# Performance work log

Measured on AMD Instinct MI355X. Metric: run time of the kernel, lower is better.

Reference implementation:

```python
"""Hybrid decoder trunk: 4 interleaved layers alternating two causal token mixers.

Layer i (i = 0..DEPTH-1) computes, with sandwich RMSNorm around every sub-layer:
  h = h + 1/2 * post0(SwiGLU_a(pre0(h)))              # macaron half-step FFN (before mixing)
  h = h +       post1(Mixer_{i mod 2}(pre1(h)))        # token mixer
  h = h + 1/2 * post2(SwiGLU_b(pre2(h)))              # macaron half-step FFN (after mixing)
Mixer 0 (even layers): chunked causal gMLP spatial gating, 128-position chunks,
  8 channel groups each with its own masked lower-triangular 128x128 matrix W_s.
Mixer 1 (odd layers): stick-breaking attention, 16 heads x 64, no softmax, no
  positional encoding, strictly causal, swept over 128-query blocks.

Inputs:  x (BATCH, SEQ, D_MODEL) float32 plus per-layer parameters.
Output:  (BATCH, SEQ, D_MODEL) residual stream after DEPTH layers.
"""
import jax, jax.numpy as jnp
from jax import lax

D_MODEL = 1024
BATCH = 32
SEQ = 2048
DEPTH = 4

N_MIXERS = 2
N_A_LAYERS = (DEPTH + 1) // 2
N_B_LAYERS = DEPTH // 2
D_FF = 2816
CHUNK = 128
A_INNER = D_MODEL
A_GROUPS = 8
A_GROUP_DIM = A_INNER // A_GROUPS
B_HEADS = 16
B_HEAD_DIM = D_MODEL // B_HEADS
Q_BLOCK = 128
RMS_EPS = 1e-6
LN_EPS = 1e-5


def rms_norm(x, g):
    xf = x.astype(jnp.float32)
    y = xf * lax.rsqrt(jnp.mean(xf * xf, axis=-1, keepdims=True) + RMS_EPS)
    return (y * g.astype(jnp.float32)).astype(x.dtype)


def layer_norm(x, g):
    xf = x.astype(jnp.float32)
    mu = jnp.mean(xf, axis=-1, keepdims=True)
    var = jnp.mean(jnp.square(xf - mu), axis=-1, keepdims=True)
    return ((xf - mu) * lax.rsqrt(var + LN_EPS) * g.astype(jnp.float32)).astype(x.dtype)


def swiglu(x, w_gate, w_up, w_down):
    return (jax.nn.silu(x @ w_gate) * (x @ w_up)) @ w_down


def chunked_gmlp(x, w_in, ln_g, w_s, b_s, w_out):
    """gMLP spatial gating within causal 128-position chunks.
    x: (B,S,D); w_in: (D, 2*A_INNER); ln_g: (A_INNER,); w_s: (G,C,C); b_s: (G,C); w_out: (A_INNER,D)."""
    bsz, seq, _ = x.shape
    h = jax.nn.gelu(x @ w_in, approximate=False)
    u, v = jnp.split(h, 2, axis=-1)
    v = layer_norm(v, ln_g)
    v = v.reshape(bsz, seq // CHUNK, CHUNK, A_GROUPS, A_GROUP_DIM)
    causal = jnp.tril(jnp.ones((CHUNK, CHUNK), dtype=bool))
    w = jnp.where(causal[None], w_s, 0.0).astype(v.dtype)
    bias = jnp.swapaxes(b_s, 0, 1)[None, None, :, :, None].astype(v.dtype)
    v = jnp.einsum('gts,bcsgd->bctgd', w, v) + bias
    y = u * v.reshape(bsz, seq, A_INNER)
    return y @ w_out


def stick_breaking_attention(x, w_qkv, w_o):
    """A[t,s] = sigmoid(z_ts) * prod_{s<j<t} (1 - sigmoid(z_tj)), s < t, in log space.
    x: (B,S,D); w_qkv: (D, 3*D) single combined q/k/v projection; w_o: (D,D)."""
    bsz, seq, _ = x.shape
    qkv = (x @ w_qkv).reshape(bsz, seq, 3, B_HEADS, B_HEAD_DIM)
    q = jnp.moveaxis(qkv[:, :, 0], 1, 2)
    k = jnp.moveaxis(qkv[:, :, 1], 1, 2)
    v = jnp.moveaxis(qkv[:, :, 2], 1, 2)
    scale = B_HEAD_DIM ** -0.5
    outs = []
    for blk in range(seq // Q_BLOCK):
        q0 = blk * Q_BLOCK
        kend = q0 + Q_BLOCK
        qb = q[:, :, q0:kend].astype(jnp.float32)
        kb = k[:, :, :kend].astype(jnp.float32)
        vb = v[:, :, :kend]
        z = jnp.einsum('bhqd,bhkd->bhqk', qb, kb) * scale
        t_idx = q0 + jnp.arange(Q_BLOCK)[:, None]
        s_idx = jnp.arange(kend)[None, :]
        strict = s_idx < t_idx
        log_keep = jnp.where(strict, jax.nn.log_sigmoid(-z), 0.0)
        later = lax.cumsum(log_keep, axis=3, reverse=True) - log_keep
        log_a = jax.nn.log_sigmoid(z) + later
        a = jnp.where(strict, jnp.exp(log_a), 0.0)
        outs.append(jnp.einsum('bhqk,bhkd->bhqd', a.astype(vb.dtype), vb))
    o = jnp.concatenate(outs, axis=2)
    o = jnp.moveaxis(o, 1, 2).reshape(bsz, seq, B_HEADS * B_HEAD_DIM)
    return o @ w_o


def setup_inputs(seed: int = 0) -> dict:
    key = jax.random.key(seed)
    ks = jax.random.split(key, 16)
    f32 = jnp.float32

    def dense(k, shape, fan_in):
        return jax.random.normal(k, shape, f32) * (fan_in ** -0.5)

    x = jax.random.normal(ks[0], (BATCH, SEQ, D_MODEL), f32)
    norm_pre = 1.0 + 0.05 * jax.random.normal(ks[1], (DEPTH, 3, D_MODEL), f32)
    norm_post = 1.0 + 0.05 * jax.random.normal(ks[2], (DEPTH, 3, D_MODEL), f32)
    ffn_w_gate = dense(ks[3], (DEPTH, 2, D_MODEL, D_FF), D_MODEL)
    ffn_w_up = dense(ks[4], (DEPTH, 2, D_MODEL, D_FF), D_MODEL)
    ffn_w_down = dense(ks[5], (DEPTH, 2, D_FF, D_MODEL), D_FF)
    a_w_in = dense(ks[6], (N_A_LAYERS, D_MODEL, 2 * A_INNER), D_MODEL)
    a_ln_g = 1.0 + 0.05 * jax.random.normal(ks[7], (N_A_LAYERS, A_INNER), f32)
    a_w_s = dense(ks[8], (N_A_LAYERS, A_GROUPS, CHUNK, CHUNK), CHUNK)
    a_b_s = 1.0 + 0.1 * jax.random.normal(ks[9], (N_A_LAYERS, A_GROUPS, CHUNK), f32)
    a_w_out = dense(ks[10], (N_A_LAYERS, A_INNER, D_MODEL), A_INNER)
    b_w_qkv = dense(ks[11], (N_B_LAYERS, D_MODEL, 3 * D_MODEL), D_MODEL)
    b_w_o = dense(ks[12], (N_B_LAYERS, D_MODEL, D_MODEL), D_MODEL)
    return {"x": x, "norm_pre": norm_pre, "norm_post": norm_post,
            "ffn_w_gate": ffn_w_gate, "ffn_w_up": ffn_w_up, "ffn_w_down": ffn_w_down,
            "a_w_in": a_w_in, "a_ln_g": a_ln_g, "a_w_s": a_w_s, "a_b_s": a_b_s,
            "a_w_out": a_w_out, "b_w_qkv": b_w_qkv, "b_w_o": b_w_o}


def reference(x, norm_pre, norm_post, ffn_w_gate, ffn_w_up, ffn_w_down,
              a_w_in, a_ln_g, a_w_s, a_b_s, a_w_out, b_w_qkv, b_w_o):
    h = x
    for layer in range(DEPTH):
        f = swiglu(rms_norm(h, norm_pre[layer, 0]),
                   ffn_w_gate[layer, 0], ffn_w_up[layer, 0], ffn_w_down[layer, 0])
        h = h + 0.5 * rms_norm(f, norm_post[layer, 0])
        hn = rms_norm(h, norm_pre[layer, 1])
        if layer % N_MIXERS == 0:
            ia = layer // N_MIXERS
            m = chunked_gmlp(hn, a_w_in[ia], a_ln_g[ia], a_w_s[ia], a_b_s[ia], a_w_out[ia])
        else:
            ib = layer // N_MIXERS
            m = stick_breaking_attention(hn, b_w_qkv[ib], b_w_o[ib])
        h = h + rms_norm(m, norm_post[layer, 1])
        f = swiglu(rms_norm(h, norm_pre[layer, 2]),
                   ffn_w_gate[layer, 1], ffn_w_up[layer, 1], ffn_w_down[layer, 1])
        h = h + 0.5 * rms_norm(f, norm_post[layer, 2])
    return h
```

## Files before the change

kernel.hip:

```cpp
#include <hip/hip_runtime.h>
#include <hip/hip_cooperative_groups.h>
#include <cstdio>
#include <cstdint>
namespace cg = cooperative_groups;
namespace pg8 {
#define PG8_LAS __attribute__((address_space(3)))
typedef unsigned short bf16_t;
typedef short bf16x8 __attribute__((ext_vector_type(8)));
typedef float f32x4 __attribute__((ext_vector_type(4)));
typedef unsigned u32x4 __attribute__((ext_vector_type(4)));
constexpr int BM = 256, BK = 64, HALF = 128, HTB = HALF * BK * 2  , STAGE_BYTES = 8 * HTB, NXCD = 8, WGM = 8;

__host__ __device__ __forceinline__ int lds_byte(int r, int c) { const int st = (r >> 4) * 2 + (c >> 5), rr = r & 15, cc = c & 31, ob = rr * 64 + cc * 2; return st * 1024 + (ob ^ (((ob >> 9) & 1) << 5)); }
__host__ __device__ __forceinline__ void stage_rc(int b, int& R, int& C) { const int st = b / 1024, sb = b % 1024, swz = sb ^ (((sb >> 9) & 1) << 5); R = (st >> 1) * 16 + swz / 64; C = (st & 1) * 32 + (swz % 64) / 2; }
__host__ __device__ __forceinline__ int perm32(int rho) { const int n = rho >> 4, i = rho & 15; return 8 * (i >> 2) + 4 * n + (i & 3); }

struct Unit { int pm, pn; };
struct Gemm { const bf16_t* A; const bf16_t* Bt; int M, N, K; };

struct StaticOrder {
    int nM, nN, nwg, G, c, i0 = 0, ni = 1 << 30;
    __host__ __device__ void init(int M, int N, int G_, int c_) { nM = M / BM; nN = N / BM; nwg = nM * nN; G = G_; c = c_; }
    __host__ __device__ bool next(int i, Unit& u) const {
        if (i >= ni) return false;
// ... 204 lines not shown
        if (RS == 2) {
#pragma unroll
            for (int bj = 0; bj < 2; ++bj) { csc[bj][0] = *(const GAS f32x4*)(rs + col0 + bj * 128); csc[bj][1] = *(const GAS f32x4*)(rs + col0 + bj * 128 + 4); }
        }
#pragma unroll
        for (int ai = 0; ai < 2; ++ai)
#pragma unroll
            for (int m = 0; m < 4; ++m) {
                const int row = row0 + ai * 128 + m * 16; bf16_t* rowp = O + (size_t)row * ldc + col0; float rs = 0.f;
                float rsc = 1.f; if (RS == 1) rsc = pre[ai * 4 + m];
#pragma unroll
                for (int bj = 0; bj < 2; ++bj) {
                    f32x4 v0 = acc[ai][bj][m][0], v1 = acc[ai][bj][m][1];
                    if (RS == 1) { v0 = v0 * rsc; v1 = v1 * rsc; }
                    if (RS == 2) { v0 = v0 * csc[bj][0]; v1 = v1 * csc[bj][1]; }
                    if (ACT == 1) { const f32x2 a = gelu_pk((f32x2){v0[0], v0[1]}), b = gelu_pk((f32x2){v0[2], v0[3]}), c = gelu_pk((f32x2){v1[0], v1[1]}), d = gelu_pk((f32x2){v1[2], v1[3]});
                        v0 = (f32x4){a.x, a.y, b.x, b.y}; v1 = (f32x4){c.x, c.y, d.x, d.y}; }
                    v0 = v0 * sc; v1 = v1 * sc;
                    if (STAT == 1) rs += (v0[0] * v0[0] + v0[1] * v0[1]) + (v0[2] * v0[2] + v0[3] * v0[3]) + (v1[0] * v1[0] + v1[1] * v1[1]) + (v1[2] * v1[2] + v1[3] * v1[3]);
                    if (STAT == 2) {
#pragma unroll
                        for (int e = 0; e < 4; ++e) { cs[bj][0][e] += v0[e]; cq[bj][0][e] += v0[e] * v0[e]; cs[bj][1][e] += v1[e]; cq[bj][1][e] += v1[e] * v1[e]; } }
                    u32x4 w; w.x = cvt_pk_bf16(v0[0], v0[1]); w.y = cvt_pk_bf16(v0[2], v0[3]); w.z = cvt_pk_bf16(v1[0], v1[1]); w.w = cvt_pk_bf16(v1[2], v1[3]);
                    *(GAS u32x4*)(rowp + bj * 128) = w; }
                if (STAT == 1) { rs += __shfl_xor(rs, 16); rs += __shfl_xor(rs, 32); if (fq == 0) *(GAS float*)(s1 + (size_t)row * 16 + u.pn * 4 + wc) = rs; }
            }
        if (STAT == 2) {
#pragma unroll
            for (int bj = 0; bj < 2; ++bj)
#pragma unroll
                for (int n = 0; n < 2; ++n)
#pragma unroll
                    for (int e = 0; e < 4; ++e) { float a = cs[bj][n][e], b = cq[bj][n][e];
#pragma unroll
                        for (int o = 1; o < 16; o <<= 1) { a += __shfl_xor(a, o); b += __shfl_xor(b, o); }
                        if (fr == 0) { const size_t slot = (size_t)(col0 + bj * 128 + 4 * n + e) * 8 + u.pm * 2 + wr; *(GAS float*)(s1 + slot) = a; *(GAS float*)(s2 + slot) = b; } }
        }
    }
};

#define LDS_WAIT() asm volatile("s_waitcnt lgkmcnt(0)" ::: "memory")
__device__ __forceinline__ float wave_sum(float v) {
#pragma unroll
    for (int o = 1; o < 64; o <<= 1) v += __shfl_xor(v, o);
    return v;
}
__device__ __forceinline__ float bf_lo(unsigned w) { return __uint_as_float(w << 16); }
__device__ __forceinline__ float bf_hi(unsigned w) { return __uint_as_float(w & 0xffff0000u); }

struct WItem { const float* W; const float* gk; bf16_t* WT; int K, N, drow0, k0, n0; };
__device__ __forceinline__ void item_load(const WItem& I, float (&v)[32], int lane) {
#pragma unroll
    for (int i = 0; i < 32; ++i) { const int kk = 2 * i + (lane >> 5); const float g = I.gk ? I.gk[I.k0 + kk] : 1.0f; v[i] = g * __builtin_nontemporal_load(I.W + (size_t)(I.k0 + kk) * I.N + I.n0 + (lane & 31)); }
}
__device__ __forceinline__ void item_store(const WItem& I, const float (&v)[32], LAS float* scr, int lane) {
#pragma unroll
    for (int i = 0; i < 32; ++i) { const int kk = 2 * i + (lane >> 5); scr[kk * 33 + (lane & 31)] = v[i]; }
    LDS_WAIT(); asm volatile("" ::: "memory");
    const int c = lane & 7;
#pragma unroll
    for (int j = 0; j < 4; ++j) { const int n = (lane >> 3) + 8 * j; const LAS float* s = scr + (8 * c) * 33 + n;
        u32x4 o; o.x = cvt_pk_bf16(s[0 * 33], s[1 * 33]); o.y = cvt_pk_bf16(s[2 * 33], s[3 * 33]); o.z = cvt_pk_bf16(s[4 * 33], s[5 * 33]); o.w = cvt_pk_bf16(s[6 * 33], s[7 * 33]);
        *(GAS u32x4*)(I.WT + (size_t)(I.drow0 + n) * I.K + I.k0 + 8 * c) = o; }
    LDS_WAIT(); asm volatile("" ::: "memory");
}

struct Ptrs {
    const float *x, *norm_pre, *norm_post, *wg, *wu, *wd, *a_win, *a_lng, *a_ws, *a_bs, *a_wout, *b_wqkv, *b_wo;
    float* out; unsigned char* ws;
};

__device__ __forceinline__ float lo_decode(unsigned hi16, int q4) { return __uint_as_float((hi16 << 16) + (unsigned)(q4 << 12)); }
__device__ __forceinline__ unsigned lo_encode(float h, unsigned hi16) {
    int d = (int)(__float_as_uint(h) - (hi16 << 16)); d = (d + 2048) >> 12; d = d > 7 ? 7 : d;
    return (unsigned)d & 0xfu;
}
struct FinStage { f32x4 v[2][2][2]; u32x4 hw[2][2]; unsigned lw[2][2]; u32x4 fw[2][2]; float sp[2]; };
template <bool HIN_F32>
__device__ __forceinline__ void fin_load(FinStage& S, const float* x, const bf16_t* HI, const unsigned char* LO, const bf16_t* f, const float* ss, int row0, int NGW, int lane) {
#pragma unroll
    for (int t = 0; t < 2; ++t) { const int row = row0 + t * NGW;
#pragma unroll
        for (int j = 0; j < 2; ++j) { const int idx = 512 * j + 8 * lane;
            if (HIN_F32) { S.v[t][j][0] = *(const GAS f32x4*)(x + (size_t)row * DM + idx); S.v[t][j][1] = *(const GAS f32x4*)(x + (size_t)row * DM + idx + 4); }
            else { S.hw[t][j] = __builtin_nontemporal_load((const GAS u32x4*)(HI + (size_t)row * DM + idx)); S.lw[t][j] = __builtin_nontemporal_load((const GAS unsigned*)(LO + (size_t)row * (DM / 2) + (idx >> 1))); }
            S.fw[t][j] = __builtin_nontemporal_load((const GAS u32x4*)(f + (size_t)row * DM + idx)); }
        S.sp[t] = *(const GAS float*)(ss + (size_t)row * 16 + (lane & 15)); }
}
template <bool HIN_F32, bool LAST>
__device__ __forceinline__ void fin_compute(FinStage& S, float* out, bf16_t* HI, unsigned char* LO, float* rs, const f32x4 (&gpv)[4], float coef, int row0, int NGW, int lane) {
#pragma unroll
    for (int t = 0; t < 2; ++t) { const int row = row0 + t * NGW; float s2 = 0.f;
        float tot = S.sp[t];
#pragma unroll
        for (int o = 1; o < 16; o <<= 1) tot += __shfl_xor(tot, o);
        const float r = coef * __builtin_amdgcn_rsqf(tot * (1.0f / DM) + RMS_EPS);
#pragma unroll
        for (int j = 0; j < 2; ++j) { const int idx = 512 * j + 8 * lane; float v[8];
            const u32x4 fw = S.fw[t][j];
            if (HIN_F32) {
#pragma unroll
                for (int e = 0; e < 8; ++e) v[e] = S.v[t][j][e >> 2][e & 3];
            } else { const u32x4 hw = S.hw[t][j]; const unsigned lw = S.lw[t][j];
#pragma unroll
                for (int e = 0; e < 8; ++e) { const unsigned w = hw[e >> 1]; v[e] = lo_decode((e & 1) ? (w >> 16) : (w & 0xffffu), (int)(lw << (28 - 4 * e)) >> 28); } }
#pragma unroll
            for (int e = 0; e < 8; ++e) { const unsigned w = fw[e >> 1]; v[e] += ((e & 1) ? bf_hi(w) : bf_lo(w)) * r * gpv[2 * j + (e >> 2)][e & 3]; }
            if (LAST) { *(GAS f32x4*)(out + (size_t)row * DM + idx) = (f32x4){v[0], v[1], v[2], v[3]}; *(GAS f32x4*)(out + (size_t)row * DM + idx + 4) = (f32x4){v[4], v[5], v[6], v[7]}; }
            else { u32x4 hw; hw.x = cvt_pk_bf16(v[0], v[1]); hw.y = cvt_pk_bf16(v[2], v[3]); hw.z = cvt_pk_bf16(v[4], v[5]); hw.w = cvt_pk_bf16(v[6], v[7]);
                unsigned lw = 0u;
#pragma unroll
                for (int e = 0; e < 8; ++e) { const unsigned w = hw[e >> 1]; lw |= lo_encode(v[e], (e & 1) ? (w >> 16) : (w & 0xffffu)) << (4 * e); s2 += v[e] * v[e]; }
                *(GAS u32x4*)(HI + (size_t)row * DM + idx) = hw; __builtin_nontemporal_store(lw, (GAS unsigned*)(LO + (size_t)row * (DM / 2) + (idx >> 1))); } }
        if (!LAST) { const float rn = __builtin_amdgcn_rsqf(wave_sum(s2) * (1.0f / DM) + RMS_EPS); if (lane == 0) *(GAS float*)(rs + row) = rn; } }
}
template <bool HIN_F32, bool LAST>
__device__ __forceinline__ void fin_phase(const float* x, float* out, bf16_t* HI, unsigned char* LO, float* rs, const bf16_t* f, const float* ss, const float* gpost, float coef, int gw, int NGW, int rend, int lane) {
    f32x4 gpv[4];
#pragma unroll
    for (int j = 0; j < 4; ++j) gpv[j] = *(const GAS f32x4*)(gpost + 512 * (j >> 1) + 8 * lane + 4 * (j & 1));
    constexpr int NS = HIN_F32 ? 2 : 3;
    FinStage S[NS];
#pragma unroll
    for (int u = 0; u < NS - 1; ++u) if (gw + 2 * NGW * u < rend) fin_load<HIN_F32>(S[u], x, HI, LO, f, ss, gw + 2 * NGW * u, NGW, lane);
    for (int base = gw; base < rend; base += 2 * NS * NGW) {
#pragma unroll
        for (int u = 0; u < NS; ++u) {
            const int rowc = base + 2 * NGW * u, rowl = rowc + 2 * NGW * (NS - 1);
            if (rowl < rend) fin_load<HIN_F32>(S[(u + NS - 1) % NS], x, HI, LO, f, ss, rowl, NGW, lane);
            if (rowc < rend) fin_compute<HIN_F32, LAST>(S[u], out, HI, LO, rs, gpv, coef, rowc, NGW, lane);
        }
    }
}
__device__ __forceinline__ void x_phase(const float* x, bf16_t* HI, float* rs, int gw, int NGW, int lane) {
    for (int row0 = gw; row0 < TOK; row0 += 4 * NGW) {
        f32x4 v[4][4];
#pragma unroll
        for (int t = 0; t < 4; ++t) { const int row = row0 + t * NGW;
#pragma unroll
            for (int j = 0; j < 4; ++j) v[t][j] = (row < TOK) ? __builtin_nontemporal_load((const GAS f32x4*)(x + (size_t)row * DM + 256 * j + 4 * lane)) : (f32x4){0.f, 0.f, 0.f, 0.f}; }
#pragma unroll
        for (int t = 0; t < 4; ++t) { const int row = row0 + t * NGW; float s2 = 0.f;
            if (row < TOK) {
#pragma unroll
                for (int j = 0; j < 4; ++j) { s2 += (v[t][j][0] * v[t][j][0] + v[t][j][1] * v[t][j][1]) + (v[t][j][2] * v[t][j][2] + v[t][j][3] * v[t][j][3]);
                    u32x2 hw; hw.x = cvt_pk_bf16(v[t][j][0], v[t][j][1]); hw.y = cvt_pk_bf16(v[t][j][2], v[t][j][3]); *(GAS u32x2*)(HI + (size_t)row * DM + 256 * j + 4 * lane) = hw; }
                const float rn = __builtin_amdgcn_rsqf(wave_sum(s2) * (1.0f / DM) + RMS_EPS); if (lane == 0) *(GAS float*)(rs + row) = rn; } }
    }
}
__device__ __forceinline__ WItem witem(const Ptrs& P, int it) {
    bf16_t* WB = (bf16_t*)(P.ws + WS_W);
    constexpr int I_FFN = (DM / 64) * (DFF / 32);
    constexpr int N_FFN = 8 * 3 * I_FFN;
    constexpr int I_AIN = 16 * 64, I_AOUT = 16 * 32, N_A = 2 * (I_AIN + I_AOUT);
    constexpr int I_BQKV = 16 * 96, I_BO = 16 * 32;
    WItem I; I.gk = nullptr;
    if (it < N_FFN) {
        const int q = it / I_FFN, r = it % I_FFN, li = q / 3, which = q % 3;
        bf16_t* base = WB + (size_t)li * W_FFN_STRIDE;
        if (which < 2) {
            const int nblk = DFF / 32, kb = r / nblk, nb = r % nblk, n0 = 32 * nb;
            I.W = (which == 0 ? P.wg : P.wu) + (size_t)li * DM * DFF; I.K = DM; I.N = DFF; I.WT = base + W_GU; I.drow0 = 256 * (n0 >> 7) + 128 * which + (n0 & 127); I.k0 = 64 * kb; I.n0 = n0;
            I.gk = P.norm_pre + (size_t)((li >> 1) * 3 + (li & 1) * 2) * DM;
        } else {
            const int nblk = DM / 32, kb = r / nblk, nb = r % nblk, n0 = 32 * nb;
            I.W = P.wd + (size_t)li * DFF * DM; I.K = DFF; I.N = DM; I.WT = base + W_DN; I.drow0 = n0; I.k0 = 64 * kb; I.n0 = n0;
        }
    } else if (it < N_FFN + N_A) {
        const int i2 = it - N_FFN, la = i2 / (I_AIN + I_AOUT), r = i2 % (I_AIN + I_AOUT);
        bf16_t* base = WB + W_A0 + (size_t)la * W_A_STRIDE;
        if (r < I_AIN) { const int nblk = 64, kb = r / nblk, nb = r % nblk; I.W = P.a_win + (size_t)la * DM * 2 * DM; I.K = DM; I.N = 2 * DM; I.WT = base + W_AIN; I.drow0 = 32 * nb; I.k0 = 64 * kb; I.n0 = 32 * nb; I.gk = P.norm_pre + (size_t)((2 * la) * 3 + 1) * DM; }
        else { const int r2 = r - I_AIN, nblk = 32, kb = r2 / nblk, nb = r2 % nblk; I.W = P.a_wout + (size_t)la * DM * DM; I.K = DM; I.N = DM; I.WT = base + W_AOUT; I.drow0 = 32 * nb; I.k0 = 64 * kb; I.n0 = 32 * nb; }
    } else {
        const int i3 = it - N_FFN - N_A, lb = i3 / (I_BQKV + I_BO), r = i3 % (I_BQKV + I_BO);
        bf16_t* base = WB + W_B0 + (size_t)lb * W_B_STRIDE;
        if (r < I_BQKV) { const int nblk = 96, kb = r / nblk, nb = r % nblk; I.W = P.b_wqkv + (size_t)lb * DM * 3 * DM; I.K = DM; I.N = 3 * DM; I.WT = base + W_BQKV; I.drow0 = 32 * nb; I.k0 = 64 * kb; I.n0 = 32 * nb; I.gk = P.norm_pre + (size_t)((2 * lb + 1) * 3 + 1) * DM; }
        else { const int r2 = r - I_BQKV, nblk = 32, kb = r2 / nblk, nb = r2 % nblk; I.W = P.b_wo + (size_t)lb * DM * DM; I.K = DM; I.N = DM; I.WT = base + W_BO; I.drow0 = 32 * nb; I.k0 = 64 * kb; I.n0 = 32 * nb; }
    }
    return I;
}
__device__ __forceinline__ void prologue_phase(const Ptrs& P, LAS unsigned char* lds, int gw, int NGW, int wave, int lane) {
    LAS float* scr = (LAS float*)(lds + wave * 16384);
    constexpr int NITEMS = 8 * 3 * ((DM / 64) * (DFF / 32)) + 2 * (16 * 64 + 16 * 32) + 2 * (16 * 96 + 16 * 32);
    float va[32], vb[32];
    if (gw < NITEMS) { WItem Ia = witem(P, gw); item_load(Ia, va, lane);
        for (int it = gw; it < NITEMS; it += 2 * NGW) {
            const int i1 = it + NGW, i2 = it + 2 * NGW; WItem Ib = Ia;
            if (i1 < NITEMS) { Ib = witem(P, i1); item_load(Ib, vb, lane); }
            item_store(Ia, va, scr, lane);
            if (i1 < NITEMS) { if (i2 < NITEMS) { Ia = witem(P, i2); item_load(Ia, va, lane); }
                item_store(Ib, vb, scr, lane); }
        } }
    x_phase(P.x, (bf16_t*)(P.ws + WS_HN), (float*)(P.ws + WS_RS), gw, NGW, lane);
}

__device__ __forceinline__ int rowmap32(int m) { return 16 * ((m >> 2) & 1) + 4 * (m >> 3) + (m & 3); }
__device__ __forceinline__ bf16x8 lds_frag(const LAS unsigned char* p) { return *(const LAS bf16x8*)p; }

__device__ __forceinline__ void spatial_phase(LAS unsigned char* lds, const bf16_t* U, const bf16_t* VT, const float* vsum, const float* vsq, const float* lng, const float* Ws, const float* bs, bf16_t* Y, int c0, int G, int nunits, int ldt) {
    int tid_ = threadIdx.x; asm volatile("" : "+v"(tid_));
    const int tid = tid_, lane = tid & 63, wid = __builtin_amdgcn_readfirstlane(tid >> 6), q = lane & 31, hh = lane >> 5;
    LAS unsigned char* Wl = lds; LAS unsigned char* Vl = lds + 32768; LAS float* st = (LAS float*)(lds + 98304);
    const bool wfixed = (G & 7) == 0;
    const int r4 = tid >> 2, sbase = (tid & 3) * 32, vswz = (r4 & 7) | (((r4 >> 4) & 1) << 3);
    const int ct = wid & 3, tp = wid >> 2, arow = ct * 32 + rowmap32(q), aswz = (arow & 7) | (((arow >> 4) & 1) << 3);
#define SP_STATS(unit_, buf_) do { if (tid < 128) { const int tok_ = ((unit_) >> 3) * 128 + tid; const GAS f32x4* p1 = (const GAS f32x4*)(vsum + (size_t)tok_ * 8); const GAS f32x4* p2 = (const GAS f32x4*)(vsq + (size_t)tok_ * 8); \
        const f32x4 a = p1[0], b = p1[1], c = p2[0], d = p2[1]; \
        const float mean = (((a[0] + a[1]) + (a[2] + a[3])) + ((b[0] + b[1]) + (b[2] + b[3]))) * (1.0f / DM), var = (((c[0] + c[1]) + (c[2] + c[3])) + ((d[0] + d[1]) + (d[2] + d[3]))) * (1.0f / DM) - mean * mean; \
        st[(buf_) * 256 + tid] = mean; st[(buf_) * 256 + 128 + tid] = __builtin_amdgcn_rsqf(fmaxf(var, 0.f) + LN_EPS); } } while (0)
#define SP_WTILE(g_) do { const float* wp = Ws + ((size_t)(g_) * 128 + r4) * 128 + sbase; \
        _Pragma("unroll") for (int c = 0; c < 4; ++c) { const f32x4 a = *(const GAS f32x4*)(wp + 8 * c), b = *(const GAS f32x4*)(wp + 8 * c + 4); const int s0 = sbase + 8 * c; float w[8] = {a[0], a[1], a[2], a[3], b[0], b[1], b[2], b[3]}; \
            _Pragma("unroll") for (int j = 0; j < 8; ++j) w[j] = (s0 + j <= r4) ? w[j] : 0.f; \
// ... 173 lines not shown
        for (unsigned j = 0; j < 16; ++j) { const unsigned c = xb_ld(&bar[XB_XCNT(j)]); sum += c; cnt += (c > 0u) ? 1u : 0u; mine = (j == x) ? c : mine; }
        if (sum == G) break;
        __builtin_amdgcn_s_sleep(1);
        if ((++sp & 255u) == 0u) { if (xb_ld(&bar[XB_TMO])) break; if (sp > XB_SPIN_CAP) { atomicAdd(&bar[XB_TMO], 1u); break; } }
    }
    nloc = mine > 0u ? mine : 1u; nx = cnt > 0u ? cnt : 1u;
}

__device__ __forceinline__ void xcd_barrier(const XcdBarrier& b) {
    asm volatile("s_waitcnt vmcnt(0)" ::: "memory");
    __syncthreads();
    if (threadIdx.x == 0) {
        unsigned* bar = b.bar;
        __builtin_amdgcn_s_waitcnt(0);
        unsigned nloc = b.st[0], nx = b.st[1];
        if (nloc == 0u) { xcd_barrier_complete(bar, b.x, nloc, nx); b.st[0] = nloc; b.st[1] = nx; }
        const unsigned old = xb_add(&bar[XB_XSUB(b.x)], 1u);
        const unsigned gen = old / nloc;
        if (old + 1u == (gen + 1u) * nloc) {
            __builtin_amdgcn_fence(__ATOMIC_RELEASE, "agent");
            asm volatile("s_waitcnt vmcnt(0)" ::: "memory");
            const unsigned og = xb_add(&bar[XB_TOP], 1u);
            const unsigned tg = og / nx;
            if (og + 1u == (tg + 1u) * nx) xb_add(&bar[XB_TOPGEN], 1u);
            else XB_SPIN(xb_ld(&bar[XB_TOPGEN]) == tg, bar);
            __builtin_amdgcn_fence(__ATOMIC_ACQUIRE, "agent");
            xb_add(&bar[XB_XGEN(b.x)], 1u);
            asm volatile("s_waitcnt vmcnt(0)" ::: "memory");
        } else {
            XB_SPIN(xb_ld(&bar[XB_XGEN(b.x)]) == gen, bar);
            __builtin_amdgcn_fence(__ATOMIC_ACQUIRE, "agent");
            asm volatile("s_waitcnt vmcnt(0)" ::: "memory");
        }
    }
    __syncthreads();
}


__device__ __forceinline__ void xcc_barrier(unsigned* bar, unsigned x, unsigned nloc) {
    asm volatile("s_waitcnt vmcnt(0)" ::: "memory");
    __syncthreads();
    if (threadIdx.x == 0) {
        const unsigned old = xb_add(&bar[4096 + 64 * x], 1u), gen = old / nloc;
        const bool last = (old + 1u == (gen + 1u) * nloc);
        if (last) xb_add(&bar[4608 + 64 * x], 1u);
        __builtin_amdgcn_fence(__ATOMIC_ACQUIRE, "agent");
        if (!last) XB_SPIN(xb_ld(&bar[4608 + 64 * x]) == gen, bar);
        asm volatile("s_waitcnt vmcnt(0)" ::: "memory");
    }
    __syncthreads();
}

#ifndef MK_MULTI
#define MK_MULTI 0
#endif
constexpr int N_PHASES = 1 + DEPTH * 10;
#ifndef PMASK
#define PMASK 0x1ff
#endif
struct Args { Ptrs p; int ph_lo, ph_hi; };
static_assert(sizeof(Args) == 15 * 8 + 8, "Args has no padding");

template <class Epi> __device__ __forceinline__ void run_gemm(LAS unsigned char* lds, const bf16_t* A, const bf16_t* Bt, int M, int N, int K, const Epi& E, int c, int i0 = 0, int ni = 1 << 30) {
    pg8::Gemm g{A, Bt, M, N, K}; pg8::StaticOrder S; S.init(M, N, (int)gridDim.x, c); S.i0 = i0; S.ni = ni;
    pg8::gemm_phase<Epi, pg8::StaticOrder, true, true>(lds, g, S, E);
}

__global__ void __launch_bounds__(NTHREADS, 2) fwd_kernel(Args a) {
    extern __shared__ __attribute__((aligned(16))) unsigned char lds_raw[];
    LAS unsigned char* lds = (LAS unsigned char*)lds_raw;
    cg::grid_group grid = cg::this_grid();
    volatile LAS unsigned* bst = (volatile LAS unsigned*)(lds + 131072 + 64);
    if (threadIdx.x < 2) bst[threadIdx.x] = 0u;
    __syncthreads();
    XcdBarrier xbar = xcd_barrier_post((unsigned*)(a.p.ws + WS_BAR), bst);
    unsigned* barw = (unsigned*)(a.p.ws + WS_BAR);
    unsigned* tick = barw + 3520;
    if (threadIdx.x == 0) { const unsigned x = xbar.x; bst[2] = (x < 8u) ? __hip_atomic_fetch_add(tick + 64 * x, 1u, __ATOMIC_RELAXED, __HIP_MEMORY_SCOPE_AGENT) : 0u; }
    __syncthreads();
    const int my_ticket = (int)bst[2];
    int vc = (int)blockIdx.x; bool local_ok = false;
    const bool xl = (gridDim.x == 256);
#define AS_GLOBAL(T, p) ((T*)(__attribute__((address_space(1))) T*)(p))
    const Ptrs& P = a.p;
    for (int ph = a.ph_lo; ph < a.ph_hi; ++ph) {
        int tid_ = threadIdx.x; asm volatile("" : "+v"(tid_));
        const int tid = tid_, lane = tid & 63, wave = __builtin_amdgcn_readfirstlane(tid >> 6), G = gridDim.x;
        const int gw = blockIdx.x * NWAVES + wave, NGW = G * NWAVES;
        const int xx = vc & 7, jj = vc >> 3;
        unsigned char* ws_ = P.ws; asm volatile("" : "+s"(ws_)); unsigned char* ws = AS_GLOBAL(unsigned char, ws_);
        bf16_t* WB = (bf16_t*)(ws + WS_W); bf16_t* HN = (bf16_t*)(ws + WS_HN); bf16_t* FB = (bf16_t*)(ws + WS_F); bf16_t* BIG = (bf16_t*)(ws + WS_BIG);
        const size_t xtok = xl ? (size_t)8192 * xx : 0; const int ldt = xl ? 8192 : TOK;
        bf16_t* RB = xl ? BIG + (size_t)xx * (24 * MiB) : BIG;
        bf16_t* ACT = RB - xtok * DFF; bf16_t* UB = RB - xtok * DM; bf16_t* VTB = RB + (xl ? (size_t)8192 * DM : (size_t)TOK * DM) - xtok;
        bf16_t* QKB = RB - xtok * 2 * DM; bf16_t* VtB = RB + (xl ? (size_t)8192 * 2 * DM : (size_t)TOK * 2 * DM) - xtok;
        float* ss = (float*)(ws + WS_SS); float* vsum = (float*)(ws + WS_VSUM); float* vsq = (float*)(ws + WS_VSQ); float* rs = (float*)(ws + WS_RS); unsigned char* LO = ws + WS_LO;
        bf16_t* YB = (bf16_t*)P.out;
        if (ph == 0) { if constexpr (PMASK & 1) prologue_phase(P, lds, gw, NGW, wave, lane); }
        else {
            const int L = (ph - 1) / 10, k = (ph - 1) % 10, mix = L & 1, lm = L >> 1;
            if (k == 0 || k == 7) {
                const int li = 2 * L + (k == 7);
                EpiSwiGLU E{ACT, rs};
                if constexpr (PMASK & 2) run_gemm(lds, HN, WB + (size_t)li * W_FFN_STRIDE + W_GU, TOK, 2 * DFF, DM, E, vc, 0, xl ? 11 : (1 << 30));
            } else if (k == 1 || k == 8 || k == 5) {
                const bf16_t* A; const bf16_t* Bt; int K;
                if (k == 5) { A = YB; K = DM; Bt = mix ? WB + W_B0 + (size_t)lm * W_B_STRIDE + W_BO : WB + W_A0 + (size_t)lm * W_A_STRIDE + W_AOUT; }
                else { const int li = 2 * L + (k == 8); A = ACT; K = DFF; Bt = WB + (size_t)li * W_FFN_STRIDE + W_DN; }
                EpiStore<0, 1, 0> E{FB, DM, 0, 1.f, ss, nullptr, nullptr};
                const int useF = L * 3 + ((k == 1) ? 0 : 2);
                const bool halfFin = xl && k != 5 && useF != 0 && useF != DEPTH * 3 - 1;
                if (xl && k != 5) {
                    const int li = 2 * L + (k == 8), pi = (k == 1) ? 0 : 2;
                    const float* gpost = P.norm_post + (size_t)(L * 3 + pi) * DM;
#pragma unroll 1
                    for (int st_ = 0; st_ < 4; ++st_) { int st = st_; asm volatile("" : "+s"(st));
                        if ((st & 1) && !halfFin) continue;
                        if (!(st & 1)) { if constexpr (PMASK & 4) run_gemm(lds, A, Bt, TOK, DM, K, E, vc, st, 2); }
                        else { if constexpr (PMASK & 8) {
                                const int f0 = (32 * xx + 16 * (st >> 1)) * 256 + jj * 128 + wave, fe = (32 * xx + 16 * (st >> 1)) * 256 + jj * 128 + 128;
                                int lane2 = lane; asm volatile("" : "+v"(lane2));
                                fin_phase<false, false>(P.x, P.out, HN, LO, rs, FB, ss, gpost, 0.5f, f0, NWAVES, fe, lane2); } }
                        if ((st == 0 && !halfFin) || (st == 1 && halfFin)) { EpiSwiGLU E2{ACT, rs};
                            if constexpr (PMASK & 2) run_gemm(lds, HN, WB + (size_t)li * W_FFN_STRIDE + W_GU, TOK, 2 * DFF, DM, E2, vc, 11, 11); }
                        if (st_ < (halfFin ? 3 : 2)) { if (local_ok) xcc_barrier(barw, xbar.x, (unsigned)(G / 8)); else xcd_barrier(xbar); }
                    }
                } else {
                    if constexpr (PMASK & 4) run_gemm(lds, A, Bt, TOK, DM, K, E, vc);
                }
            } else if (k == 2 || k == 6 || k == 9) {
                if (xl && k != 6 && !(L == 0 && k == 2) && !(L == DEPTH - 1 && k == 9)) continue;
                const int pi = (k == 2) ? 0 : (k == 6) ? 1 : 2;
                const float* gpost = P.norm_post + (size_t)(L * 3 + pi) * DM;
                const float coef = (k == 6) ? 1.0f : 0.5f;
                if constexpr (PMASK & 8) {
                    const int f0 = xl ? (32 * xx + jj) * 256 + wave : gw, fs = xl ? NWAVES : NGW, fe = xl ? (32 * xx + jj) * 256 + 256 : TOK;
                    if (L == 0 && k == 2) fin_phase<true, false>(P.x, P.out, HN, LO, rs, FB, ss, gpost, coef, f0, fs, fe, lane);
                    else if (L == DEPTH - 1 && k == 9) fin_phase<false, true>(P.x, P.out, HN, LO, rs, FB, ss, gpost, coef, f0, fs, fe, lane);
                    else fin_phase<false, false>(P.x, P.out, HN, LO, rs, FB, ss, gpost, coef, f0, fs, fe, lane);
                }
            } else if (k == 3) {
                if (!mix) {
                    const bf16_t* Wi = WB + W_A0 + (size_t)lm * W_A_STRIDE + W_AIN;
                    EpiStore<1, 0, 1> E1{UB, DM, 0, 1.f, nullptr, nullptr, rs};
                    if constexpr (PMASK & 16) run_gemm(lds, HN, Wi, TOK, DM, DM, E1, vc);
                    EpiStore<1, 2, 2> E2{VTB, ldt, 0, 1.f, vsum, vsq, rs};
                    if constexpr (PMASK & 256) run_gemm(lds, Wi + (size_t)DM * DM, HN, DM, TOK, DM, E2, vc);
                } else {
                    const bf16_t* Wq = WB + W_B0 + (size_t)lm * W_B_STRIDE + W_BQKV;
                    EpiStore<0, 0, 1> E1{QKB, 2 * DM, 4, QSCALE, nullptr, nullptr, rs};
                    if constexpr (PMASK & 32) run_gemm(lds, HN, Wq, TOK, 2 * DM, DM, E1, vc);
                    EpiStore<0, 0, 2> E2{VtB, ldt, 0, 1.f, nullptr, nullptr, rs};
                    if constexpr (PMASK & 32) run_gemm(lds, Wq + (size_t)2 * DM * DM, HN, DM, TOK, DM, E2, vc);
                }
            } else {
                if (!mix) { if constexpr (PMASK & 64) spatial_phase(lds, UB, VTB, vsum, vsq, P.a_lng + (size_t)lm * DM, P.a_ws + (size_t)lm * 8 * 128 * 128, P.a_bs + (size_t)lm * 8 * 128, YB, xl ? 512 * xx + jj : (int)blockIdx.x, xl ? 32 : G, xl ? 512 * (xx + 1) : (TOK / 128) * 8, ldt); }
                else { if constexpr (PMASK & 128) attn_phase(lds, QKB, VtB, YB, xl ? 64 * xx + jj : (int)blockIdx.x, xl ? 32 : G, xl ? 64 * (xx + 1) : NB * NH, ldt); }
            }
        }
        if (ph + 1 < a.ph_hi) {
            if (a.ph_hi > 4096) grid.sync();
            else if (ph == 0 || !local_ok) xcd_barrier(xbar);
            else xcc_barrier(barw, xbar.x, (unsigned)(G / 8));
            if (ph == 0 && xl && xbar.x < 8u) {
                bool even = true;
                for (int j = 0; j < 8; ++j) even = even && (__hip_atomic_load(tick + 64 * j, __ATOMIC_RELAXED, __HIP_MEMORY_SCOPE_AGENT) == (unsigned)(G / 8));
                if (even) { vc = my_ticket * 8 + (int)xbar.x; local_ok = true; } }
        }
    }
}

extern "C" void kernel_launch(void* const* d_in, const int* in_sizes, int n_in, void* d_out, int out_size, void* d_ws, size_t ws_size, hipStream_t stream) {
    static int grid = 0;
    if (grid == 0) {
        if (n_in != 13 || in_sizes[0] != TOK * DM || out_size != TOK * DM || ws_size < WS_END) {
            fprintf(stderr, "kernel_launch: unexpected shapes (n_in %d, in0 %d, out %d, ws %zu need %zu); nothing launched\n", n_in, n_in > 0 ? in_sizes[0] : -1, out_size, ws_size, (size_t)WS_END); grid = -1; return; }
        int dev = 0, cus = 0, per_cu = 0;
        if (hipGetDevice(&dev) != hipSuccess || hipDeviceGetAttribute(&cus, hipDeviceAttributeMultiprocessorCount, dev) != hipSuccess) { fprintf(stderr, "kernel_launch: device query failed\n"); grid = -1; return; }
        if (hipFuncSetAttribute((const void*)fwd_kernel, hipFuncAttributeMaxDynamicSharedMemorySize, LDS_BYTES) != hipSuccess) { fprintf(stderr, "kernel_launch: hipFuncSetAttribute failed\n"); grid = -1; return; }
        if (hipOccupancyMaxActiveBlocksPerMultiprocessor(&per_cu, (const void*)fwd_kernel, NTHREADS, LDS_BYTES) != hipSuccess || per_cu < 1) { fprintf(stderr, "kernel_launch: occupancy query says %d blocks per CU\n", per_cu); per_cu = 1; }
        (void)hipGetLastError();
        grid = cus;
        fprintf(stderr, "kernel_launch: grid %d (cus %d, per_cu %d)\n", grid, cus, per_cu);
    }
    if (grid < 0) return;
    if (hipMemsetAsync((char*)d_ws + WS_BAR, 0, BAR_BYTES, stream) != hipSuccess) { fprintf(stderr, "kernel_launch: hipMemsetAsync failed\n"); return; }
    Args a{};
    const float** pp = (const float**)&a.p;
    for (int i = 0; i < 13; ++i) pp[i] = (const float*)d_in[i];
    a.p.out = (float*)d_out; a.p.ws = (unsigned char*)d_ws;
#if MK_MULTI
    for (int ph = 0; ph < N_PHASES; ++ph) { a.ph_lo = ph; a.ph_hi = ph + 1; hipLaunchKernelGGL(fwd_kernel, dim3(grid), dim3(NTHREADS), LDS_BYTES, stream, a); }
#else
    a.ph_lo = 0; a.ph_hi = N_PHASES;
    void* args[] = {&a};
    const hipError_t e = hipLaunchCooperativeKernel((const void*)fwd_kernel, dim3(grid), dim3(NTHREADS), args, LDS_BYTES, stream);
    if (e != hipSuccess) fprintf(stderr, "kernel_launch: cooperative launch failed: %s (grid %d)\n", hipGetErrorString(e), grid);
#endif
}
```

Before: 11.63 ms.

## Drop split half-step finalize interleaving; add nontemporal I/O and global-space pointers

Removes the scheme that split the down-projection GEMM into halves and ran each half's residual/RMSNorm finalize in between them. The finalize now runs as its own phase for every half-step FFN, and the gate/up GEMM is issued between the two down-projection halves. The f32 finalize path now uses a three-stage load pipeline instead of two. Input x reads and final output writes use nontemporal hints, and kernel pointers are cast to the global address space. This simplifies scheduling and may let the compiler emit cheaper global memory ops, but it gives up the overlap the split scheme provided.

```diff
diff --git a/kernel.hip b/kernel.hip
--- a/kernel.hip
+++ b/kernel.hip
@@ -310,7 +310,7 @@
     for (int t = 0; t < 2; ++t) { const int row = row0 + t * NGW;
 #pragma unroll
         for (int j = 0; j < 2; ++j) { const int idx = 512 * j + 8 * lane;
-            if (HIN_F32) { S.v[t][j][0] = *(const GAS f32x4*)(x + (size_t)row * DM + idx); S.v[t][j][1] = *(const GAS f32x4*)(x + (size_t)row * DM + idx + 4); }
+            if (HIN_F32) { S.v[t][j][0] = __builtin_nontemporal_load((const GAS f32x4*)(x + (size_t)row * DM + idx)); S.v[t][j][1] = __builtin_nontemporal_load((const GAS f32x4*)(x + (size_t)row * DM + idx + 4)); }
             else { S.hw[t][j] = __builtin_nontemporal_load((const GAS u32x4*)(HI + (size_t)row * DM + idx)); S.lw[t][j] = __builtin_nontemporal_load((const GAS unsigned*)(LO + (size_t)row * (DM / 2) + (idx >> 1))); }
             S.fw[t][j] = __builtin_nontemporal_load((const GAS u32x4*)(f + (size_t)row * DM + idx)); }
         S.sp[t] = *(const GAS float*)(ss + (size_t)row * 16 + (lane & 15)); }
@@ -334,7 +334,7 @@
                 for (int e = 0; e < 8; ++e) { const unsigned w = hw[e >> 1]; v[e] = lo_decode((e & 1) ? (w >> 16) : (w & 0xffffu), (int)(lw << (28 - 4 * e)) >> 28); } }
 #pragma unroll
             for (int e = 0; e < 8; ++e) { const unsigned w = fw[e >> 1]; v[e] += ((e & 1) ? bf_hi(w) : bf_lo(w)) * r * gpv[2 * j + (e >> 2)][e & 3]; }
-            if (LAST) { *(GAS f32x4*)(out + (size_t)row * DM + idx) = (f32x4){v[0], v[1], v[2], v[3]}; *(GAS f32x4*)(out + (size_t)row * DM + idx + 4) = (f32x4){v[4], v[5], v[6], v[7]}; }
+            if (LAST) { __builtin_nontemporal_store((f32x4){v[0], v[1], v[2], v[3]}, (GAS f32x4*)(out + (size_t)row * DM + idx)); __builtin_nontemporal_store((f32x4){v[4], v[5], v[6], v[7]}, (GAS f32x4*)(out + (size_t)row * DM + idx + 4)); }
             else { u32x4 hw; hw.x = cvt_pk_bf16(v[0], v[1]); hw.y = cvt_pk_bf16(v[2], v[3]); hw.z = cvt_pk_bf16(v[4], v[5]); hw.w = cvt_pk_bf16(v[6], v[7]);
                 unsigned lw = 0u;
 #pragma unroll
@@ -347,15 +347,14 @@
     f32x4 gpv[4];
 #pragma unroll
     for (int j = 0; j < 4; ++j) gpv[j] = *(const GAS f32x4*)(gpost + 512 * (j >> 1) + 8 * lane + 4 * (j & 1));
-    constexpr int NS = HIN_F32 ? 2 : 3;
-    FinStage S[NS];
-#pragma unroll
-    for (int u = 0; u < NS - 1; ++u) if (gw + 2 * NGW * u < rend) fin_load<HIN_F32>(S[u], x, HI, LO, f, ss, gw + 2 * NGW * u, NGW, lane);
-    for (int base = gw; base < rend; base += 2 * NS * NGW) {
-#pragma unroll
-        for (int u = 0; u < NS; ++u) {
-            const int rowc = base + 2 * NGW * u, rowl = rowc + 2 * NGW * (NS - 1);
-            if (rowl < rend) fin_load<HIN_F32>(S[(u + NS - 1) % NS], x, HI, LO, f, ss, rowl, NGW, lane);
+    FinStage S[3];
+    fin_load<HIN_F32>(S[0], x, HI, LO, f, ss, gw, NGW, lane);
+    if (gw + 2 * NGW < rend) fin_load<HIN_F32>(S[1], x, HI, LO, f, ss, gw + 2 * NGW, NGW, lane);
+    for (int base = gw; base < rend; base += 6 * NGW) {
+#pragma unroll
+        for (int u = 0; u < 3; ++u) {
+            const int rowc = base + 2 * NGW * u, rowl = rowc + 4 * NGW;
+            if (rowl < rend) fin_load<HIN_F32>(S[(u + 2) % 3], x, HI, LO, f, ss, rowl, NGW, lane);
             if (rowc < rend) fin_compute<HIN_F32, LAST>(S[u], out, HI, LO, rs, gpv, coef, rowc, NGW, lane);
         }
     }
@@ -695,7 +694,10 @@
     int vc = (int)blockIdx.x; bool local_ok = false;
     const bool xl = (gridDim.x == 256);
 #define AS_GLOBAL(T, p) ((T*)(__attribute__((address_space(1))) T*)(p))
-    const Ptrs& P = a.p;
+    Ptrs P;
+    P.x = AS_GLOBAL(const float, a.p.x); P.norm_pre = AS_GLOBAL(const float, a.p.norm_pre); P.norm_post = AS_GLOBAL(const float, a.p.norm_post); P.wg = AS_GLOBAL(const float, a.p.wg); P.wu = AS_GLOBAL(const float, a.p.wu);
+    P.wd = AS_GLOBAL(const float, a.p.wd); P.a_win = AS_GLOBAL(const float, a.p.a_win); P.a_lng = AS_GLOBAL(const float, a.p.a_lng); P.a_ws = AS_GLOBAL(const float, a.p.a_ws); P.a_bs = AS_GLOBAL(const float, a.p.a_bs);
+    P.a_wout = AS_GLOBAL(const float, a.p.a_wout); P.b_wqkv = AS_GLOBAL(const float, a.p.b_wqkv); P.b_wo = AS_GLOBAL(const float, a.p.b_wo); P.out = AS_GLOBAL(float, a.p.out); P.ws = AS_GLOBAL(unsigned char, a.p.ws);
     for (int ph = a.ph_lo; ph < a.ph_hi; ++ph) {
         int tid_ = threadIdx.x; asm volatile("" : "+v"(tid_));
         const int tid = tid_, lane = tid & 63, wave = __builtin_amdgcn_readfirstlane(tid >> 6), G = gridDim.x;
@@ -721,28 +723,17 @@
                 if (k == 5) { A = YB; K = DM; Bt = mix ? WB + W_B0 + (size_t)lm * W_B_STRIDE + W_BO : WB + W_A0 + (size_t)lm * W_A_STRIDE + W_AOUT; }
                 else { const int li = 2 * L + (k == 8); A = ACT; K = DFF; Bt = WB + (size_t)li * W_FFN_STRIDE + W_DN; }
                 EpiStore<0, 1, 0> E{FB, DM, 0, 1.f, ss, nullptr, nullptr};
-                const int useF = L * 3 + ((k == 1) ? 0 : 2);
-                const bool halfFin = xl && k != 5 && useF != 0 && useF != DEPTH * 3 - 1;
                 if (xl && k != 5) {
-                    const int li = 2 * L + (k == 8), pi = (k == 1) ? 0 : 2;
-                    const float* gpost = P.norm_post + (size_t)(L * 3 + pi) * DM;
-#pragma unroll 1
-                    for (int st_ = 0; st_ < 4; ++st_) { int st = st_; asm volatile("" : "+s"(st));
-                        if ((st & 1) && !halfFin) continue;
-                        if (!(st & 1)) { if constexpr (PMASK & 4) run_gemm(lds, A, Bt, TOK, DM, K, E, vc, st, 2); }
-                        else { if constexpr (PMASK & 8) {
-                                const int f0 = (32 * xx + 16 * (st >> 1)) * 256 + jj * 128 + wave, fe = (32 * xx + 16 * (st >> 1)) * 256 + jj * 128 + 128;
-                                int lane2 = lane; asm volatile("" : "+v"(lane2));
-                                fin_phase<false, false>(P.x, P.out, HN, LO, rs, FB, ss, gpost, 0.5f, f0, NWAVES, fe, lane2); } }
-                        if ((st == 0 && !halfFin) || (st == 1 && halfFin)) { EpiSwiGLU E2{ACT, rs};
-                            if constexpr (PMASK & 2) run_gemm(lds, HN, WB + (size_t)li * W_FFN_STRIDE + W_GU, TOK, 2 * DFF, DM, E2, vc, 11, 11); }
-                        if (st_ < (halfFin ? 3 : 2)) { if (local_ok) xcc_barrier(barw, xbar.x, (unsigned)(G / 8)); else xcd_barrier(xbar); }
-                    }
+                    const int li = 2 * L + (k == 8);
+                    if constexpr (PMASK & 4) run_gemm(lds, A, Bt, TOK, DM, K, E, vc, 0, 2);
+                    { EpiSwiGLU E2{ACT, rs};
+                      if constexpr (PMASK & 2) run_gemm(lds, HN, WB + (size_t)li * W_FFN_STRIDE + W_GU, TOK, 2 * DFF, DM, E2, vc, 11, 11); }
+                    if (local_ok) xcc_barrier(barw, xbar.x, (unsigned)(G / 8)); else xcd_barrier(xbar);
+                    if constexpr (PMASK & 4) run_gemm(lds, A, Bt, TOK, DM, K, E, vc, 2, 2);
                 } else {
                     if constexpr (PMASK & 4) run_gemm(lds, A, Bt, TOK, DM, K, E, vc);
                 }
             } else if (k == 2 || k == 6 || k == 9) {
-                if (xl && k != 6 && !(L == 0 && k == 2) && !(L == DEPTH - 1 && k == 9)) continue;
                 const int pi = (k == 2) ? 0 : (k == 6) ? 1 : 2;
                 const float* gpost = P.norm_post + (size_t)(L * 3 + pi) * DM;
                 const float coef = (k == 6) ? 1.0f : 0.5f;
```

Result: no change. 11.55 ms (-0.7%).
